# Optimization experiments

Measured on AMD Instinct MI355X. Metric: run time of the kernel, lower is better.

The kernel has to match this reference:

```python
"""One post-norm (DeepNorm) hybrid decoder layer with a gated parallel token-mixing sublayer and a squared-ReLU MLP.

Mixing sublayer (Griffin-style gated parallel merge):
  h = x (post-norm residual stream, already normalised by the previous layer's LayerNorm)
  proj = h @ w_in  -> columns split into: [dilated-attention q/k/v for 3 head groups | differential-attention q1,q2,k1,k2,v | two D-wide gate pre-activations]
  branch A: LongNet dilated causal sliding-window attention, head groups with (window, dilation) = (128,1),(512,4),(2048,16); keys gathered by stride;
            the groups' outputs for each head slot are combined with weights proportional to their softmax denominators; projected to D by w_proj_a
  branch B: causal differential attention (softmax(q1k1) - lambda*softmax(q2k2)) V, per-head RMSNorm, *(1-lambda_init); projected to D by w_proj_b
  both branches add a shared T5 relative-position bias (32 log buckets, one table for all heads of both mixers)
  merged = sigmoid(g_A)*y_A + sigmoid(g_B)*y_B ; mix = merged @ w_out
  x1 = LayerNorm(alpha*x + mix)
Channel sublayer: y = LayerNorm(alpha*x1 + relu(x1 @ w_mlp1)^2 @ w_mlp2)

Inputs: x (BATCH, SEQ, D_MODEL) float32 plus per-layer parameters (leading DEPTH axis) and the shared bias table.
Output: (BATCH, SEQ, D_MODEL).
"""
import math
import jax, jax.numpy as jnp
from jax import lax
import numpy as np

D_MODEL = 1024
BATCH = 4
SEQ = 8192
DEPTH = 1

HEAD_DIM = 64
DIL_PAIRS = ((128, 1), (512, 4), (2048, 16))
N_GROUPS = len(DIL_PAIRS)
H_A = 8
H_B = 8
DV_B = 2 * HEAD_DIM
D_FF = 4 * D_MODEL
NUM_BUCKETS = 32
T5_MAX_DISTANCE = 128
BLK = 128
LN_EPS = 1e-5
NEG_INF = -1e30
H_TOTAL = N_GROUPS * H_A + H_B
W_A_OUT = H_A * HEAD_DIM
W_B_OUT = H_B * DV_B
COLS_A = 3 * N_GROUPS * H_A * HEAD_DIM
COLS_B_QK = 4 * H_B * HEAD_DIM
COLS_B = COLS_B_QK + H_B * DV_B
COLS_GATE = 2 * D_MODEL
COLS_IN = COLS_A + COLS_B + COLS_GATE
DEEPNORM_ALPHA = (2.0 * DEPTH) ** 0.25
DEEPNORM_BETA = (8.0 * DEPTH) ** -0.25


def t5_bucket(dist):
    """Causal T5 bucketing of non-negative query-key token distances."""
    n = jnp.maximum(dist, 0)
    max_exact = NUM_BUCKETS // 2
    nf = jnp.maximum(n, 1).astype(jnp.float32)
    large = max_exact + (jnp.log(nf / max_exact) / math.log(T5_MAX_DISTANCE / max_exact)
                         * (NUM_BUCKETS - max_exact)).astype(jnp.int32)
    large = jnp.minimum(large, NUM_BUCKETS - 1)
    return jnp.where(n < max_exact, n, large)


def layer_norm(x, g, b):
    xf = x.astype(jnp.float32)
    mu = jnp.mean(xf, axis=-1, keepdims=True)
    var = jnp.mean(jnp.square(xf - mu), axis=-1, keepdims=True)
    return ((xf - mu) * lax.rsqrt(var + LN_EPS) * g + b).astype(x.dtype)


def rms_norm(x, g):
    xf = x.astype(jnp.float32)
    return xf * lax.rsqrt(jnp.mean(jnp.square(xf), axis=-1, keepdims=True) + LN_EPS) * g


def dilated_group_attention(q, k, v, bias_table, dil, n_steps):
    """Causal dilated sliding window: query t attends t, t-d, ..., t-n_steps*d.
    q,k,v: (B,S,H,dh); bias_table: (NUM_BUCKETS,H).
    Returns normalised outputs (B,S,H,dh) and log softmax denominators (B,S,H)."""
    B, S, H, dh = q.shape
    L = S // dil
    nb = -(-L // BLK)
    Lp = nb * BLK

    def to_blocks(t):
        t = t.reshape(B, L, dil, H, dh).transpose(0, 2, 1, 3, 4)
        t = jnp.pad(t, ((0, 0), (0, 0), (0, Lp - L), (0, 0), (0, 0)))
        return t.reshape(B, dil, nb, BLK, H, dh)

    def with_prev(t):
        prev = jnp.pad(t, ((0, 0), (0, 0), (1, 0), (0, 0), (0, 0), (0, 0)))[:, :, :-1]
        return jnp.concatenate([prev, t], axis=3)

    qb = to_blocks(q * (HEAD_DIM ** -0.5))
    kw = with_prev(to_blocks(k))
    vw = with_prev(to_blocks(v))
    s = jnp.einsum('brnqhd,brnkhd->brnhqk', qb, kw).astype(jnp.float32)

    qi = jnp.arange(BLK)[:, None]
    ki = jnp.arange(2 * BLK)[None, :]
    steps = BLK + qi - ki
    bias = bias_table[t5_bucket(steps * dil)].astype(jnp.float32).transpose(2, 0, 1)
    in_band = (steps >= 0) & (steps <= n_steps)
    first_ok = (jnp.arange(nb)[:, None, None] > 0) | (ki >= BLK)[None]
    valid = in_band[None] & first_ok
    s = jnp.where(valid[None, None, :, None], s + bias, NEG_INF)

    m = jnp.max(s, axis=-1, keepdims=True)
    p = jnp.exp(s - m)
    den = jnp.sum(p, axis=-1, keepdims=True)
    o = jnp.einsum('brnhqk,brnkhd->brnqhd', p, vw) / jnp.moveaxis(den, 3, 4)
    lse = jnp.moveaxis((m + jnp.log(den))[..., 0], 3, 4)

    o = o.reshape(B, dil, Lp, H, dh)[:, :, :L].transpose(0, 2, 1, 3, 4).reshape(B, S, H, dh)
    lse = lse.reshape(B, dil, Lp, H)[:, :, :L].transpose(0, 2, 1, 3).reshape(B, S, H)
    return o, lse


def diff_attention(q1, q2, k1, k2, v, bias_table, lam):
    """Causal differential attention swept over 128-query blocks.
    q*,k*: (B,S,H,dh); v: (B,S,H,2dh); bias_table: (NUM_BUCKETS,H); lam: scalar."""
    B, S, H, dh = q1.shape
    nb = S // BLK
    kpos = jnp.arange(S)
    scale = HEAD_DIM ** -0.5

    def block(n):
        qpos = n * BLK + jnp.arange(BLK)
        dist = qpos[:, None] - kpos[None, :]
        bias = bias_table[t5_bucket(dist)].astype(jnp.float32).transpose(2, 0, 1)
        causal = dist >= 0

        def attn_map(qf, kf):
            qb = lax.dynamic_slice_in_dim(qf, n * BLK, BLK, axis=1)
            s = jnp.einsum('bqhd,bkhd->bhqk', qb, kf).astype(jnp.float32) * scale + bias
            return jax.nn.softmax(jnp.where(causal, s, NEG_INF), axis=-1)

        a = attn_map(q1, k1) - lam * attn_map(q2, k2)
        return jnp.einsum('bhqk,bkhe->bqhe', a, v)

    out = lax.map(block, jnp.arange(nb))
    return out.transpose(1, 0, 2, 3, 4).reshape(B, S, H, DV_B)


def mixing_sublayer(h, w_in, b_gate, lq1, lk1, lq2, lk2, subln_g, rel_bias,
                    w_proj_a, w_proj_b, w_out, layer_idx):
    B, S, D = h.shape
    proj = h @ w_in

    pa = proj[..., :COLS_A].reshape(B, S, 3, N_GROUPS, H_A, HEAD_DIM)
    outs, lses = [], []
    for g, (win, dil) in enumerate(DIL_PAIRS):
        o, l = dilated_group_attention(pa[:, :, 0, g], pa[:, :, 1, g], pa[:, :, 2, g],
                                       rel_bias[:, g * H_A:(g + 1) * H_A], dil, win // dil)
        outs.append(o)
        lses.append(l)
    wts = jax.nn.softmax(jnp.stack(lses), axis=0)
    o_a = jnp.sum(wts[..., None] * jnp.stack(outs), axis=0)
    y_a = o_a.reshape(B, S, W_A_OUT).astype(h.dtype) @ w_proj_a

    pb = proj[..., COLS_A:COLS_A + COLS_B]
    qk = pb[..., :COLS_B_QK].reshape(B, S, 4, H_B, HEAD_DIM)
    v_b = pb[..., COLS_B_QK:].reshape(B, S, H_B, DV_B)
    lam_init = 0.8 - 0.6 * math.exp(-0.3 * layer_idx)
    lam = (jnp.exp(jnp.sum(lq1.astype(jnp.float32) * lk1.astype(jnp.float32)))
           - jnp.exp(jnp.sum(lq2.astype(jnp.float32) * lk2.astype(jnp.float32))) + lam_init)
    o_b = diff_attention(qk[:, :, 0], qk[:, :, 1], qk[:, :, 2], qk[:, :, 3], v_b,
                         rel_bias[:, N_GROUPS * H_A:], lam)
    o_b = rms_norm(o_b, subln_g) * (1.0 - lam_init)
    y_b = o_b.reshape(B, S, W_B_OUT).astype(h.dtype) @ w_proj_b

    gates = jax.nn.sigmoid(proj[..., COLS_A + COLS_B:] + b_gate).reshape(B, S, 2, D)
    return (gates[:, :, 0] * y_a + gates[:, :, 1] * y_b) @ w_out


def setup_inputs(seed: int = 0) -> dict:
    key = jax.random.key(seed)
    ks = jax.random.split(key, 20)
    nrm = jax.random.normal
    beta = DEEPNORM_BETA
    col_scale = np.ones((COLS_IN,), dtype=np.float32)
    col_scale[2 * N_GROUPS * H_A * HEAD_DIM:COLS_A] = beta
    col_scale[COLS_A + COLS_B_QK:COLS_A + COLS_B] = beta
    return {
        "x": nrm(ks[0], (BATCH, SEQ, D_MODEL), jnp.float32),
        "w_in": nrm(ks[1], (DEPTH, D_MODEL, COLS_IN), jnp.float32) * (D_MODEL ** -0.5) * jnp.asarray(col_scale),
        "b_gate": 0.1 * nrm(ks[2], (DEPTH, COLS_GATE), jnp.float32),
        "lambda_q1": 0.1 * nrm(ks[3], (DEPTH, HEAD_DIM), jnp.float32),
        "lambda_k1": 0.1 * nrm(ks[4], (DEPTH, HEAD_DIM), jnp.float32),
        "lambda_q2": 0.1 * nrm(ks[5], (DEPTH, HEAD_DIM), jnp.float32),
        "lambda_k2": 0.1 * nrm(ks[6], (DEPTH, HEAD_DIM), jnp.float32),
        "subln_g": 1.0 + 0.05 * nrm(ks[7], (DEPTH, DV_B), jnp.float32),
        "rel_bias": 0.1 * nrm(ks[8], (NUM_BUCKETS, H_TOTAL), jnp.float32),
        "w_proj_a": nrm(ks[9], (DEPTH, W_A_OUT, D_MODEL), jnp.float32) * beta * (W_A_OUT ** -0.5),
        "w_proj_b": nrm(ks[10], (DEPTH, W_B_OUT, D_MODEL), jnp.float32) * beta * (W_B_OUT ** -0.5),
        "w_out": nrm(ks[11], (DEPTH, D_MODEL, D_MODEL), jnp.float32) * beta * (D_MODEL ** -0.5),
        "ln1_g": 1.0 + 0.05 * nrm(ks[12], (DEPTH, D_MODEL), jnp.float32),
        "ln1_b": 0.02 * nrm(ks[13], (DEPTH, D_MODEL), jnp.float32),
        "ln2_g": 1.0 + 0.05 * nrm(ks[14], (DEPTH, D_MODEL), jnp.float32),
        "ln2_b": 0.02 * nrm(ks[15], (DEPTH, D_MODEL), jnp.float32),
        "w_mlp1": nrm(ks[16], (DEPTH, D_MODEL, D_FF), jnp.float32) * beta * (D_MODEL ** -0.5),
        "w_mlp2": nrm(ks[17], (DEPTH, D_FF, D_MODEL), jnp.float32) * beta * (D_FF ** -0.5),
    }


def reference(x, w_in, b_gate, lambda_q1, lambda_k1, lambda_q2, lambda_k2, subln_g, rel_bias,
              w_proj_a, w_proj_b, w_out, ln1_g, ln1_b, ln2_g, ln2_b, w_mlp1, w_mlp2):
    h = x
    for l in range(DEPTH):
        mix = mixing_sublayer(h, w_in[l], b_gate[l], lambda_q1[l], lambda_k1[l], lambda_q2[l],
                              lambda_k2[l], subln_g[l], rel_bias, w_proj_a[l], w_proj_b[l],
                              w_out[l], l)
        h = layer_norm(DEEPNORM_ALPHA * h + mix, ln1_g[l], ln1_b[l])
        ff = jnp.square(jax.nn.relu(h @ w_mlp1[l])) @ w_mlp2[l]
        h = layer_norm(DEEPNORM_ALPHA * h + ff, ln2_g[l], ln2_b[l])
    return h
```

## Files before the change

kernel.hip:

```cpp
#include <hip/hip_runtime.h>
#include <hip/hip_cooperative_groups.h>
#include <cstdio>
#include <cstdint>
namespace cg = cooperative_groups;
namespace pg8 {
#define PG8_LAS __attribute__((address_space(3)))
typedef unsigned short bf16_t;
typedef short bf16x8 __attribute__((ext_vector_type(8)));
typedef float f32x4 __attribute__((ext_vector_type(4)));
typedef unsigned u32x4 __attribute__((ext_vector_type(4)));
constexpr int BM = 256, BK = 64, HALF = 128, HTB = HALF * BK * 2  , STAGE_BYTES = 8 * HTB, NXCD = 8, WGM = 8;

__host__ __device__ __forceinline__ int lds_byte(int r, int c) { const int st = (r >> 4) * 2 + (c >> 5), rr = r & 15, cc = c & 31, ob = rr * 64 + cc * 2; return st * 1024 + (ob ^ (((ob >> 9) & 1) << 5)); }
__host__ __device__ __forceinline__ void stage_rc(int b, int& R, int& C) { const int st = b / 1024, sb = b % 1024, swz = sb ^ (((sb >> 9) & 1) << 5); R = (st >> 1) * 16 + swz / 64; C = (st & 1) * 32 + (swz % 64) / 2; }
__host__ __device__ __forceinline__ int perm32(int rho) { const int n = rho >> 4, i = rho & 15; return 8 * (i >> 2) + 4 * n + (i & 3); }

struct Unit { int pm, pn; };
struct Gemm { const bf16_t* A; const bf16_t* Bt; int M, N, K; };

struct StaticOrder {
    int nM, nN, nwg, G, c;
    __host__ __device__ void init(int M, int N, int G_, int c_) { nM = M / BM; nN = N / BM; nwg = nM * nN; G = G_; c = c_; }
    __host__ __device__ bool next(int i, Unit& u) const {
        const long L = (long)i * G + c; if (L >= nwg) return false;
// ... 481 lines not shown
  asm volatile("s_waitcnt lgkmcnt(0)\n\ts_barrier":::"memory");
  __builtin_amdgcn_sched_barrier(0);
  #undef DMA_K
  #undef DMA_V
  #undef CMASK
  #undef START
  #undef RESC
  #undef ROT
}
constexpr int ATTN_LDS_BYTES=LDS_BYTES;
#undef SBAR
#undef WAIT_BAR
}
constexpr int SEQ = 8192, DMODEL = 1024, M = 4 * SEQ, FF = 4096, COLS_A = 4608, COLS_B2 = 5120;
constexpr float LN_EPS = 1e-5f, LOG2E = 1.4426950408889634f;
constexpr float DN_ALPHA = 1.189207115002721f;
constexpr size_t MiB = 1u << 20;
constexpr size_t WS_WIN = 0, WS_WPA = 19 * MiB, WS_WPB = 20 * MiB, WS_WO = 22 * MiB, WS_W1 = 24 * MiB, WS_W2 = 32 * MiB;
constexpr size_t WS_R1 = 40 * MiB;
constexpr size_t WS_R2 = 328 * MiB;
constexpr size_t WS_OG = WS_R2, WS_LSE = WS_R2 + 96 * MiB;
constexpr size_t WS_XB = 427 * MiB;
constexpr size_t WS_OA = WS_R1, WS_QB = WS_R1 + 32 * MiB, WS_O1 = WS_R1 + 224 * MiB, WS_O2 = WS_R2;
constexpr size_t WS_OB = WS_R1 + 32 * MiB, WS_GATES = WS_R1 + 96 * MiB, WS_TMP = WS_R1 + 224 * MiB, WS_MERGED = WS_XB;
constexpr size_t WS_Z = WS_R1, WS_X1B = WS_XB, WS_H = WS_R1 + 128 * MiB, WS_CTL = 496 * MiB, CTL_BYTES = 16384, WS_END = 497 * MiB;
constexpr int RING_BYTES = 131072, LDS_BYTES = 147456;

#define GAS __attribute__((address_space(1)))
#define LAS __attribute__((address_space(3)))
typedef unsigned short bf16;
typedef unsigned v4u __attribute__((ext_vector_type(4)));
typedef unsigned v2u __attribute__((ext_vector_type(2)));
typedef float f32x4 __attribute__((ext_vector_type(4)));
typedef float f32x16 __attribute__((ext_vector_type(16)));
typedef short bf16x8 __attribute__((ext_vector_type(8)));
typedef short s16x4 __attribute__((ext_vector_type(4)));
#define LDS_WAIT() asm volatile("s_waitcnt lgkmcnt(0)" ::: "memory")
__device__ __forceinline__ unsigned f2bf(float f) { unsigned u = __builtin_bit_cast(unsigned, f); return (u + 0x7fffu + ((u >> 16) & 1u)) >> 16; }
__device__ __forceinline__ unsigned pk2(float lo, float hi) { return f2bf(lo) | (f2bf(hi) << 16); }
__device__ __forceinline__ float blo(unsigned w) { return __uint_as_float(w << 16); }
__device__ __forceinline__ float bhi(unsigned w) { return __uint_as_float(w & 0xffff0000u); }
__device__ __forceinline__ float wave_sum(float v) {
#pragma unroll
    for (int o = 1; o < 64; o <<= 1) v += __shfl_xor(v, o);
    return v;
}
__device__ __forceinline__ int t5_bucket(int n) {
    if (n < 16) return n;
    const float v = logf((float)n / 16.0f) / 2.0794415416798357f * 16.0f;
    int l = 16 + (int)v; return l > 31 ? 31 : l;
}
__device__ __forceinline__ void p0_transpose_item(const float* W, int K, int N, bf16* WT, LAS float* scr, int item, int lane) {
    const int nblk = N / 32, kb = item / nblk, nb = item % nblk, k0 = 64 * kb, n0 = 32 * nb;
#pragma unroll 8
    for (int i = 0; i < 32; ++i) { const int kk = 2 * i + (lane >> 5); scr[kk * 33 + (lane & 31)] = W[(size_t)(k0 + kk) * N + n0 + (lane & 31)]; }
    LDS_WAIT(); asm volatile("" ::: "memory");
    const int c = lane & 7;
#pragma unroll
    for (int j = 0; j < 4; ++j) { const int n = (lane >> 3) + 8 * j; const LAS float* s = scr + (8 * c) * 33 + n;
        v4u o; o.x = pk2(s[0 * 33], s[1 * 33]); o.y = pk2(s[2 * 33], s[3 * 33]); o.z = pk2(s[4 * 33], s[5 * 33]); o.w = pk2(s[6 * 33], s[7 * 33]);
        *(v4u*)(WT + (size_t)(n0 + n) * K + k0 + 8 * c) = o; }
    LDS_WAIT(); asm volatile("" ::: "memory");
}

namespace attn_a {
constexpr int KP = 144, VP = 192, LDS_KS = 0, LDS_VS = 384 * KP, LDS_TAB = 384 * KP + 384 * VP;
typedef __attribute__((address_space(3))) const char* lds_cptr;
typedef short v4i16_t __attribute__((ext_vector_type(4)));
__device__ __forceinline__ s16x4 vtr(lds_cptr p) { return __builtin_bit_cast(s16x4, __builtin_amdgcn_ds_read_tr16_b64_v4i16((__attribute__((address_space(3))) v4i16_t*)p)); }
typedef float f32x2_t __attribute__((ext_vector_type(2))); typedef __bf16 bf16x2_t __attribute__((ext_vector_type(2)));
__device__ __forceinline__ unsigned cvtpk(float lo, float hi) { f32x2_t v = {lo, hi}; bf16x2_t b = __builtin_convertvector(v, bf16x2_t); return __builtin_bit_cast(unsigned, b); }
__device__ __forceinline__ void unit(int g, int h, int blk, const bf16* qa, const bf16* ka, const bf16* va, bf16* og, float* lse, const float* rel_bias, LAS unsigned char* lds) {
    const int tid = threadIdx.x, lane = tid & 63, r32 = lane & 31, hi = lane >> 5; const int wid = __builtin_amdgcn_readfirstlane(tid >> 6);
    const int sh = 2 * g, Lm1 = (SEQ >> sh) - 1, p0 = blk * 256;
    const bool first = ((p0 & Lm1) == 0);
    const size_t gofs = (size_t)g * ((size_t)M * 512);
    const bf16* kg = ka + gofs + h * 64; const bf16* vg = va + gofs + h * 64;
#pragma unroll
    for (int it = 0; it < 6; ++it) { const int idx = it * 512 + tid, row = idx >> 3, ch = idx & 7; const long prow = (long)p0 - 128 + row;
        v4u kv4 = {0u, 0u, 0u, 0u}, vv4 = {0u, 0u, 0u, 0u};
        if (!(first && row < 128)) { kv4 = *(const v4u*)(kg + prow * 512 + ch * 8); vv4 = *(const v4u*)(vg + prow * 512 + ch * 8); }
        *(LAS v4u*)(lds + LDS_KS + row * KP + ch * 16) = kv4; *(LAS v4u*)(lds + LDS_VS + row * VP + ch * 16) = vv4; }
    LAS float* tab = (LAS float*)(lds + LDS_TAB);
    if (tid < 129) tab[tid] = rel_bias[t5_bucket(tid << sh) * 32 + g * 8 + h] * LOG2E;
    bf16x8 qr[4];
    { const bf16* qrow = qa + gofs + (size_t)(p0 + wid * 32 + r32) * 512 + h * 64 + hi * 8;
#pragma unroll
      for (int d0 = 0; d0 < 4; ++d0) qr[d0] = *(const bf16x8*)(qrow + d0 * 16); }
    __syncthreads();
    f32x16 S[5];
    { const LAS unsigned char* kb = lds + LDS_KS + (wid * 32 + r32) * KP + hi * 16;
#pragma unroll
      for (int c = 0; c < 5; ++c) { f32x16 a = {};
#pragma unroll
          for (int d0 = 0; d0 < 4; ++d0) { const bf16x8 kf = *(const LAS bf16x8*)(kb + c * 32 * KP + d0 * 32); a = __builtin_amdgcn_mfma_f32_32x32x16_bf16(kf, qr[d0], a, 0, 0, 0); }
          S[c] = a; } }
    float mx = -1e30f;
#pragma unroll
    for (int c = 0; c < 5; ++c)
#pragma unroll
        for (int i = 0; i < 16; ++i) { const int cr = (i & 3) + 8 * (i >> 2) + 4 * hi; const int steps = r32 + 128 - 32 * c - cr;
            bool valid = (steps >= 0) && (steps <= 128); if (first) valid = valid && (wid * 32 + 32 * c + cr >= 128);
            const int si = steps < 0 ? 0 : (steps > 128 ? 128 : steps);
            const float v = valid ? S[c][i] + tab[si] : -1e30f; S[c][i] = v; mx = fmaxf(mx, v); }
    mx = fmaxf(mx, __shfl_xor(mx, 32));
    float l = 0.f;
#pragma unroll
    for (int c = 0; c < 5; ++c)
#pragma unroll
        for (int i = 0; i < 16; ++i) { const float p = __builtin_amdgcn_exp2f(S[c][i] - mx); S[c][i] = p; l += p; }
    l += __shfl_xor(l, 32);
    f32x16 O[2]; O[0] = f32x16{}; O[1] = f32x16{};
    { const lds_cptr vb = (lds_cptr)(lds + LDS_VS) + (wid * 32 + 4 * hi + ((lane & 15) >> 2)) * VP + ((lane >> 4) & 1) * 32 + (lane & 3) * 8;
#pragma unroll
      for (int c = 0; c < 5; ++c)
#pragma unroll
          for (int s = 0; s < 2; ++s) { v4u pw; pw.x = cvtpk(S[c][8 * s], S[c][8 * s + 1]); pw.y = cvtpk(S[c][8 * s + 2], S[c][8 * s + 3]); pw.z = cvtpk(S[c][8 * s + 4], S[c][8 * s + 5]); pw.w = cvtpk(S[c][8 * s + 6], S[c][8 * s + 7]);
              const bf16x8 pk = __builtin_bit_cast(bf16x8, pw);
#pragma unroll
              for (int db = 0; db < 2; ++db) { const s16x4 lo = vtr(vb + (c * 32 + 16 * s) * VP + db * 64), h4 = vtr(vb + (c * 32 + 16 * s + 8) * VP + db * 64);
                  const bf16x8 vf = (bf16x8){lo[0], lo[1], lo[2], lo[3], h4[0], h4[1], h4[2], h4[3]};
                  O[db] = __builtin_amdgcn_mfma_f32_32x32x16_bf16(vf, pk, O[db], 0, 0, 0); } } }
    const float rl = 1.0f / l;
    const int p = p0 + wid * 32 + r32, bb = p >> 13, pp = p & 8191, rr = pp >> (13 - sh), ii = pp & Lm1; const int tok = (bb << 13) + (ii << sh) + rr;
    bf16* orow = og + gofs + (size_t)tok * 512 + h * 64 + 4 * hi;
#pragma unroll
    for (int db = 0; db < 2; ++db)
#pragma unroll
        for (int k4 = 0; k4 < 4; ++k4) { v2u w; w.x = cvtpk(O[db][4 * k4] * rl, O[db][4 * k4 + 1] * rl); w.y = cvtpk(O[db][4 * k4 + 2] * rl, O[db][4 * k4 + 3] * rl);
            *(v2u*)(orow + 32 * db + 8 * k4) = w; }
    if (hi == 0) lse[(size_t)g * ((size_t)M * 8) + (size_t)tok * 8 + h] = mx + __builtin_amdgcn_logf(l);
    __syncthreads();
}
}
namespace attn_b2 {
constexpr int KBUF = 8192, VBUF = 16384, NKS = 4, NVS = 5, L_K = 0, L_V = NKS * KBUF, L_END = NKS * KBUF + NVS * VBUF;
typedef __attribute__((address_space(3))) const char* lds_cptr;
using attn_a::vtr; using attn_a::cvtpk;
__device__ __forceinline__ void glds16(const void* gsrc, unsigned lds_dst) { unsigned keep;
    asm volatile("s_mov_b32 %0, m0\n\ts_mov_b32 m0, %2\n\ts_nop 0\n\tglobal_load_lds_dwordx4 %1, off\n\ts_mov_b32 m0, %0" : "=&s"(keep) : "v"(gsrc), "s"(lds_dst) : "memory"); }
template <int THR> __device__ __forceinline__ void unit(int qb, const bf16* Q, const bf16* K, const bf16* V, bf16* O, attn_body::lds_fptr tab, LAS unsigned char* lds) {
    const int tid = threadIdx.x, lane = tid & 63, r32 = lane & 31, hi = lane >> 5; const int wid = __builtin_amdgcn_readfirstlane(tid >> 6);
    const int q0 = qb * 256, NT = 4 * qb + 4, qrel = wid * 32 + r32;
    const unsigned lds0 = (unsigned)(uintptr_t)lds;
    const int krow = 8 * wid + (lane >> 3), kc = (lane & 7) ^ ((krow >> 1) & 7);
    const bf16* ksrc = K + krow * 64 + kc * 8;
    const int vrow0 = 8 * wid + (lane >> 4), vrow1 = vrow0 + 4, vc0 = (lane & 15) ^ ((vrow0 & 3) << 2), vc1 = (lane & 15) ^ ((vrow1 & 3) << 2);
    const bf16* vsrc0 = V + vrow0 * 128 + vc0 * 8; const bf16* vsrc1 = V + vrow1 * 128 + vc1 * 8;
    const unsigned kdst = lds0 + L_K + wid * 1024, vdst = lds0 + L_V + wid * 2048;
#define B2_DMA(tile, ks, vs) do { const int tt_ = (tile) < NT ? (tile) : NT - 1; \
        glds16(ksrc + (size_t)tt_ * 4096, (unsigned)__builtin_amdgcn_readfirstlane(kdst + (ks) * KBUF)); \
        glds16(vsrc0 + (size_t)tt_ * 8192, (unsigned)__builtin_amdgcn_readfirstlane(vdst + (vs) * VBUF)); \
        glds16(vsrc1 + (size_t)tt_ * 8192, (unsigned)__builtin_amdgcn_readfirstlane(vdst + (vs) * VBUF + 1024)); } while (0)
#define B2_WAITBAR(n) asm volatile("s_waitcnt vmcnt(" #n ") lgkmcnt(0)\n\ts_barrier" ::: "memory")
    B2_DMA(0, 0, 0); B2_DMA(1, 1, 1); B2_DMA(2, 2, 2);
    bf16x8 qr[4];
    { const bf16* qrow = Q + (size_t)(q0 + qrel) * 64 + hi * 8;
#pragma unroll
      for (int d0 = 0; d0 < 4; ++d0) qr[d0] = *(const bf16x8*)(qrow + d0 * 16); }
    asm volatile("s_waitcnt vmcnt(0)" ::: "memory");
    B2_WAITBAR(0);
    float m = 0.f, l = 0.f;
    f32x16 negm = f32x16{};
    f32x16 Oa[4]; Oa[0] = f32x16{}; Oa[1] = f32x16{}; Oa[2] = f32x16{}; Oa[3] = f32x16{};
    bf16x8 pk[4];
    const int sw = (r32 >> 1) & 7;
    int aK[4];
#pragma unroll
    for (int d0 = 0; d0 < 4; ++d0) aK[d0] = L_K + r32 * 128 + (((2 * d0 + hi) ^ sw) << 4);
    const int q4 = (lane & 15) >> 2, blk = (lane >> 4) & 1, p = lane & 3;
    int aV[4];
#pragma unroll
    for (int db = 0; db < 4; ++db) aV[db] = L_V + (4 * hi + q4) * 256 + ((((db ^ q4) << 2) + blk * 2 + (p >> 1)) << 4) + (p & 1) * 8;
    const lds_cptr L3 = (lds_cptr)lds;
    int ks = 0, vs = 0;
#define B2_PV(vslot) do { const int vo_ = (vslot) * VBUF; \
_Pragma("unroll") \
        for (int s = 0; s < 4; ++s) \
_Pragma("unroll") \
            for (int db = 0; db < 4; ++db) { const s16x4 lo = vtr(L3 + aV[db] + vo_ + s * 4096), h4 = vtr(L3 + aV[db] + vo_ + s * 4096 + 2048); \
                const bf16x8 vf = (bf16x8){lo[0], lo[1], lo[2], lo[3], h4[0], h4[1], h4[2], h4[3]}; \
                Oa[db] = __builtin_amdgcn_mfma_f32_32x32x16_bf16(vf, pk[s], Oa[db], 0, 0, 0); } } while (0)
#define MX3(a, b, c) __builtin_fmaxf(__builtin_fmaxf((a), (b)), (c))
#define B2_STEP(t, HASPREV) do { \
        { const int k3 = (ks + 3) & 3; int v3 = vs + 3; v3 = v3 >= NVS ? v3 - NVS : v3; B2_DMA((t) + 3, k3, v3); } \
        f32x16 p0 = negm, p1 = negm; \
_Pragma("unroll") \
        for (int d0 = 0; d0 < 4; ++d0) { const bf16x8 kf0 = *(const LAS bf16x8*)(lds + aK[d0] + ks * KBUF), kf1 = *(const LAS bf16x8*)(lds + aK[d0] + ks * KBUF + 4096); \
            p0 = __builtin_amdgcn_mfma_f32_32x32x16_bf16(kf0, qr[d0], p0, 0, 0, 0); p1 = __builtin_amdgcn_mfma_f32_32x32x16_bf16(kf1, qr[d0], p1, 0, 0, 0); } \
        if ((t) >= NT - 6) attn_body::bmask(p0, p1, (t) - (NT - 4), qrel, hi, tab); \
        float ra = MX3(p0[0], p0[1], p1[0]), rb = MX3(p0[2], p0[3], p1[1]); ra = MX3(ra, p1[2], p1[3]); \
_Pragma("unroll") \
        for (int i = 4; i < 16; i += 4) { ra = MX3(ra, p0[i], p0[i + 1]); rb = MX3(rb, p0[i + 2], p0[i + 3]); ra = MX3(ra, p1[i], p1[i + 1]); rb = MX3(rb, p1[i + 2], p1[i + 3]); } \
        float rm = fmaxf(ra, rb); rm = fmaxf(rm, __shfl_xor(rm, 32)); \
        const bool resc = !(HASPREV) || __any(rm > (float)THR); \
        float al = 1.f; \
        if (resc) { const float dl = (HASPREV) ? fmaxf(rm, 0.f) : rm; m += dl; if (HASPREV) { al = __builtin_amdgcn_exp2f(-dl); l *= al; } \
_Pragma("unroll") \
            for (int i = 0; i < 16; ++i) { p0[i] -= dl; p1[i] -= dl; negm[i] = -m; } } \
        float sum = 0.f; \
_Pragma("unroll") \
        for (int i = 0; i < 16; ++i) { p0[i] = __builtin_amdgcn_exp2f(p0[i]); p1[i] = __builtin_amdgcn_exp2f(p1[i]); sum += p0[i] + p1[i]; } \
        l += sum; \
        if (HASPREV) { const int vp_ = vs == 0 ? NVS - 1 : vs - 1; B2_PV(vp_); } \
        if (resc) { \
_Pragma("unroll") \
            for (int db = 0; db < 4; ++db) \
_Pragma("unroll") \
                for (int i = 0; i < 16; ++i) Oa[db][i] *= al; } \
_Pragma("unroll") \
        for (int s = 0; s < 2; ++s) { v4u w0, w1; \
            w0.x = cvtpk(p0[8 * s], p0[8 * s + 1]); w0.y = cvtpk(p0[8 * s + 2], p0[8 * s + 3]); w0.z = cvtpk(p0[8 * s + 4], p0[8 * s + 5]); w0.w = cvtpk(p0[8 * s + 6], p0[8 * s + 7]); \
            w1.x = cvtpk(p1[8 * s], p1[8 * s + 1]); w1.y = cvtpk(p1[8 * s + 2], p1[8 * s + 3]); w1.z = cvtpk(p1[8 * s + 4], p1[8 * s + 5]); w1.w = cvtpk(p1[8 * s + 6], p1[8 * s + 7]); \
            pk[s] = __builtin_bit_cast(bf16x8, w0); pk[2 + s] = __builtin_bit_cast(bf16x8, w1); } \
        ks = (ks + 1) & 3; vs = vs + 1 == NVS ? 0 : vs + 1; \
        B2_WAITBAR(6); \
    } while (0)
    B2_STEP(0, false);
    for (int t = 1; t < NT; ++t) B2_STEP(t, true);
    { const int vp_ = vs == 0 ? NVS - 1 : vs - 1; B2_PV(vp_); }
#undef B2_STEP
#undef MX3
#undef B2_PV
#undef B2_DMA
    l += __shfl_xor(l, 32);
    const float rl = 1.0f / l;
    bf16* orow = O + (size_t)(q0 + qrel) * 1024 + 4 * hi;
#pragma unroll
    for (int db = 0; db < 4; ++db)
#pragma unroll
        for (int k4 = 0; k4 < 4; ++k4) { v2u w; w.x = cvtpk(Oa[db][4 * k4] * rl, Oa[db][4 * k4 + 1] * rl); w.y = cvtpk(Oa[db][4 * k4 + 2] * rl, Oa[db][4 * k4 + 3] * rl);
            *(v2u*)(orow + 32 * db + 8 * k4) = w; }
    B2_WAITBAR(0);
#undef B2_WAITBAR
}
}

#define XB_TMO      128
#define XB_XCNT(j)  (256  + 64 * (j))
#define XB_XSUB(j)  (1280 + 64 * (j))
#define XB_XGEN(j)  (2304 + 64 * (j))
#define XB_TOP      3328
#define XB_TOPGEN   3392
#define XCD_BAR_WORDS 3456
#define XB_SPIN_CAP (1u << 18)

__device__ __forceinline__ unsigned xb_ld(unsigned* p)              { return __hip_atomic_load(p, __ATOMIC_RELAXED, __HIP_MEMORY_SCOPE_AGENT); }
__device__ __forceinline__ unsigned xb_add(unsigned* p, unsigned v) { return __hip_atomic_fetch_add(p, v, __ATOMIC_RELAXED, __HIP_MEMORY_SCOPE_AGENT); }
__device__ __forceinline__ unsigned xb_xcc_id() { return (unsigned)__builtin_amdgcn_s_getreg((3 << 11) | 20) & 0xFu; }
#define XB_SPIN(cond, bar) do { unsigned _sp = 0; while (cond) { __builtin_amdgcn_s_sleep(1); \
    if ((++_sp & 255u) == 0u) { if (xb_ld(&(bar)[XB_TMO])) break; if (_sp > XB_SPIN_CAP) { atomicAdd(&(bar)[XB_TMO], 1u); break; } } } } while (0)

struct XcdBarrier {
    unsigned* bar; unsigned x;
    volatile LAS unsigned* st;
};

__device__ __forceinline__ XcdBarrier xcd_barrier_post(unsigned* bar, volatile LAS unsigned* st) {
    XcdBarrier b; b.bar = bar; b.x = xb_xcc_id(); b.st = st;
    if (threadIdx.x == 0) (void)xb_add(&bar[XB_XCNT(b.x)], 1u);
    return b;
}
__device__ __forceinline__ void xcd_barrier_complete(unsigned* bar, unsigned x, unsigned& nloc, unsigned& nx) {
    const unsigned G = gridDim.x * gridDim.y * gridDim.z;
    unsigned sum, cnt, mine, sp = 0u;
    for (;;) {
        sum = 0u; cnt = 0u; mine = 0u;
#pragma unroll
        for (unsigned j = 0; j < 16; ++j) { const unsigned c = xb_ld(&bar[XB_XCNT(j)]); sum += c; cnt += (c > 0u) ? 1u : 0u; mine = (j == x) ? c : mine; }
        if (sum == G) break;
        __builtin_amdgcn_s_sleep(1);
        if ((++sp & 255u) == 0u) { if (xb_ld(&bar[XB_TMO])) break; if (sp > XB_SPIN_CAP) { atomicAdd(&bar[XB_TMO], 1u); break; } }
    }
    nloc = mine > 0u ? mine : 1u; nx = cnt > 0u ? cnt : 1u;
}

__device__ __forceinline__ void xcd_barrier(const XcdBarrier& b) {
    asm volatile("s_waitcnt vmcnt(0)" ::: "memory");
    __syncthreads();
    if (threadIdx.x == 0) {
        unsigned* bar = b.bar;
        __builtin_amdgcn_s_waitcnt(0);
        unsigned nloc = b.st[0], nx = b.st[1];
        if (nloc == 0u) { xcd_barrier_complete(bar, b.x, nloc, nx); b.st[0] = nloc; b.st[1] = nx; }
        const unsigned old = xb_add(&bar[XB_XSUB(b.x)], 1u);
        const unsigned gen = old / nloc;
        if (old + 1u == (gen + 1u) * nloc) {
            __builtin_amdgcn_fence(__ATOMIC_RELEASE, "agent");
            asm volatile("s_waitcnt vmcnt(0)" ::: "memory");
            const unsigned og = xb_add(&bar[XB_TOP], 1u);
            const unsigned tg = og / nx;
            if (og + 1u == (tg + 1u) * nx) xb_add(&bar[XB_TOPGEN], 1u);
            else XB_SPIN(xb_ld(&bar[XB_TOPGEN]) == tg, bar);
            __builtin_amdgcn_fence(__ATOMIC_ACQUIRE, "agent");
            xb_add(&bar[XB_XGEN(b.x)], 1u);
            asm volatile("s_waitcnt vmcnt(0)" ::: "memory");
        } else {
            XB_SPIN(xb_ld(&bar[XB_XGEN(b.x)]) == gen, bar);
            __builtin_amdgcn_fence(__ATOMIC_ACQUIRE, "agent");
            asm volatile("s_waitcnt vmcnt(0)" ::: "memory");
        }
    }
    __syncthreads();
}
// ... 24 lines not shown
            for (int j = 0; j < 4; ++j) { v[r][j] = v[r][j] - mean; s2 += (v[r][j].x * v[r][j].x + v[r][j].y * v[r][j].y) + (v[r][j].z * v[r][j].z + v[r][j].w * v[r][j].w); }
            rstd[r] = 1.f / sqrtf(wave_sum(s2) * (1.f / 1024.f) + LN_EPS); }
#pragma unroll
        for (int r = 0; r < 2; ++r) { const size_t m = (size_t)(m0 + r * ngw); f32x4* fo = (f32x4*)(fout + m * 1024) + lane;
#pragma unroll
            for (int j = 0; j < 4; ++j) { v[r][j] = v[r][j] * rstd[r] * gv[j] + bv[j]; fo[64 * j] = v[r][j]; }
            if (bout) { v2u* bo = (v2u*)(bout + m * 1024) + lane;
#pragma unroll
                for (int j = 0; j < 4; ++j) { v2u w; w.x = pk2(v[r][j].x, v[r][j].y); w.y = pk2(v[r][j].z, v[r][j].w); bo[64 * j] = w; } } }
    }
}

__global__ void __launch_bounds__(512, 2) fwd_mega(Args args) {
    extern __shared__ __attribute__((aligned(16))) unsigned char lds[];
    cg::grid_group grid = cg::this_grid();
    LAS unsigned char* L = (LAS unsigned char*)lds;
    volatile LAS unsigned* bst = (volatile LAS unsigned*)(L + LDS_BYTES - 16);
    if (threadIdx.x < 2) bst[threadIdx.x] = 0u;
    __syncthreads();
    const XcdBarrier xbar = xcd_barrier_post((unsigned*)(args.ws + WS_CTL), bst);
    grid.sync();
#define TIDS const int tid = threadIdx.x, lane = tid & 63, wave = __builtin_amdgcn_readfirstlane(tid >> 6); (void)tid; (void)lane; (void)wave
#define GRIDV const int G = gridDim.x, bx = blockIdx.x, vcu = (bx & 7) * (G >> 3) + (bx >> 3); (void)vcu
#define WSP(name, off) bf16* name = (bf16*)(args.ws + (off))
#define IN(k) (args.ph_lo <= (k) && (k) < args.ph_hi)
#define SEAM(k) do { if (IN(k) && IN((k) + 1)) xcd_barrier(xbar); } while (0)

    if (IN(0)) {
        TIDS; GRIDV; const int gw = vcu * 8 + wave, ngw = G * 8; const float* x = args.in[0];
        WSP(WinT, WS_WIN); WSP(WpaT, WS_WPA); WSP(WpbT, WS_WPB); WSP(WoT, WS_WO); WSP(W1T, WS_W1); WSP(W2T, WS_W2); WSP(XB, WS_XB);
        LAS float* scr = (LAS float*)(L + wave * 16384);
        constexpr int I_IN = 16 * 304, I_PA = 8 * 32, I_PB = 16 * 32, I_O = 16 * 32, I_1 = 16 * 128, I_2 = 64 * 32;
        constexpr int NITEMS = I_IN + I_PA + I_PB + I_O + I_1 + I_2;
        for (int it = gw; it < NITEMS; it += ngw) {
            int r = it;
            if (r < I_IN) { p0_transpose_item(args.in[1], 1024, 9728, WinT, scr, r, lane); continue; } r -= I_IN;
            if (r < I_PA) { p0_transpose_item(args.in[9], 512, 1024, WpaT, scr, r, lane); continue; } r -= I_PA;
            if (r < I_PB) { p0_transpose_item(args.in[10], 1024, 1024, WpbT, scr, r, lane); continue; } r -= I_PB;
            if (r < I_O) { p0_transpose_item(args.in[11], 1024, 1024, WoT, scr, r, lane); continue; } r -= I_O;
            if (r < I_1) { p0_transpose_item(args.in[16], 1024, 4096, W1T, scr, r, lane); continue; } r -= I_1;
            p0_transpose_item(args.in[17], 4096, 1024, W2T, scr, r, lane);
        }
        for (int m = gw; m < M; m += ngw) {
            const f32x4* xr = (const f32x4*)(x + (size_t)m * 1024) + lane; v2u* bo = (v2u*)(XB + (size_t)m * 1024) + lane;
#pragma unroll
            for (int j = 0; j < 4; ++j) { const f32x4 v = xr[64 * j]; v2u w; w.x = pk2(v.x, v.y); w.y = pk2(v.z, v.w); bo[64 * j] = w; }
        }
    }
    SEAM(0);
    if (IN(1)) {
        GRIDV; WSP(XB, WS_XB); WSP(WinT, WS_WIN); WSP(QA, WS_R1);
        pg8::Gemm g{XB, WinT, M, COLS_A, 1024}; pg8::StaticOrder S; S.init(M, COLS_A, G, bx);
        pg8::EpiA E{QA};
        pg8::gemm_phase<pg8::EpiA, pg8::StaticOrder, true, true>(L, g, S, E);
    }
    SEAM(1);
    if (IN(2)) {
        GRIDV; WSP(QA, WS_R1); WSP(OG, WS_OG); float* LSE = (float*)(args.ws + WS_LSE);
        const bf16* KA = QA + (size_t)3 * M * 512; const bf16* VA = KA + (size_t)3 * M * 512;
        for (int u = vcu; u < 3072; u += G) attn_a::unit(u >> 10, (u >> 7) & 7, u & 127, QA, KA, VA, OG, LSE, args.in[8], L);
    }
    SEAM(2);
    if (IN(3)) {
        { TIDS; GRIDV; const int gw = vcu * 8 + wave, ngw = G * 8; WSP(OG, WS_OG); const float* LSE = (const float*)(args.ws + WS_LSE); WSP(OA, WS_OA);
          for (int m = gw; m < M; m += ngw) {
            { const int hh = lane >> 3; float l0 = LSE[(size_t)m * 8 + hh], l1 = LSE[(size_t)M * 8 + (size_t)m * 8 + hh], l2 = LSE[(size_t)2 * M * 8 + (size_t)m * 8 + hh];
              const float mx = fmaxf(l0, fmaxf(l1, l2)); float w0 = exp2f(l0 - mx), w1 = exp2f(l1 - mx), w2 = exp2f(l2 - mx); const float rs = 1.f / (w0 + w1 + w2); w0 *= rs; w1 *= rs; w2 *= rs;
              const v4u a = *(const v4u*)(OG + (size_t)m * 512 + lane * 8), b = *(const v4u*)(OG + (size_t)M * 512 + (size_t)m * 512 + lane * 8), c = *(const v4u*)(OG + (size_t)2 * M * 512 + (size_t)m * 512 + lane * 8);
              v4u o;
              o.x = pk2(w0 * blo(a.x) + w1 * blo(b.x) + w2 * blo(c.x), w0 * bhi(a.x) + w1 * bhi(b.x) + w2 * bhi(c.x));
              o.y = pk2(w0 * blo(a.y) + w1 * blo(b.y) + w2 * blo(c.y), w0 * bhi(a.y) + w1 * bhi(b.y) + w2 * bhi(c.y));
              o.z = pk2(w0 * blo(a.z) + w1 * blo(b.z) + w2 * blo(c.z), w0 * bhi(a.z) + w1 * bhi(b.z) + w2 * bhi(c.z));
              o.w = pk2(w0 * blo(a.w) + w1 * blo(b.w) + w2 * blo(c.w), w0 * bhi(a.w) + w1 * bhi(b.w) + w2 * bhi(c.w));
              *(v4u*)(OA + (size_t)m * 512 + lane * 8) = o; }
          } }
        GRIDV; WSP(XB, WS_XB); WSP(WinT, WS_WIN); WSP(QB, WS_QB);
        pg8::Gemm g{XB, WinT + (size_t)COLS_A * 1024, M, 3072, 1024}; pg8::StaticOrder S; S.init(M, 3072, G, bx);
        pg8::EpiB E{QB};
        pg8::gemm_phase<pg8::EpiB, pg8::StaticOrder, true, true>(L, g, S, E);
    }
    SEAM(3);
    if (IN(4)) {
        TIDS; GRIDV; WSP(QB, WS_QB); WSP(O1, WS_O1); WSP(O2, WS_O2);
        LAS float* btab = (LAS float*)(L + 116736);
        const float* rb = args.in[8];
        for (int i = tid; i < 8 * 640; i += 512) { const int hh = i / 640, d = i - hh * 640 - 255;
            btab[i] = d < 0 ? -INFINITY : (d < 128 ? (rb[t5_bucket(d) * 32 + 24 + hh] - rb[31 * 32 + 24 + hh]) * LOG2E : 0.f); }
        __syncthreads();
        const bf16* KB = QB + (size_t)M * 1024; const bf16* VB = KB + (size_t)M * 1024;
        for (int i = 0; i < 8; ++i) {
            const int sq = (vcu >> 3) * 2 + (i >> 2), k = i & 3, s = vcu & 7;
            const int qb = (k == 0) ? s : (k == 1) ? 15 - s : (k == 2) ? 16 + s : 31 - s;
            const int mp = sq & 1, hh = (sq >> 1) & 7, bb = sq >> 4;
            const size_t rb0 = (size_t)bb * SEQ * 1024;
            const size_t qk0 = (size_t)((bb * 16 + mp * 8 + hh) * SEQ) * 64, v0 = (size_t)((bb * 8 + hh) * SEQ) * 128;
            attn_b2::unit<8>(qb, QB + qk0, KB + qk0, VB + v0, (mp ? O2 : O1) + rb0 + hh * 128, (attn_body::lds_fptr)(btab + hh * 640), L);
        }
    }
    SEAM(4);
    if (IN(5)) {
        { TIDS; GRIDV; const int gw = vcu * 8 + wave, ngw = G * 8; WSP(O1, WS_O1); WSP(O2, WS_O2); WSP(OB, WS_OB);
          const float d1 = wave_sum(args.in[3][lane] * args.in[4][lane]), d2 = wave_sum(args.in[5][lane] * args.in[6][lane]);
          const float lam = expf(d1) - expf(d2) + 0.2f;
          const float* sg = args.in[7] + (lane & 7) * 16;
          float gsc[16];
#pragma unroll
          for (int e = 0; e < 16; ++e) gsc[e] = sg[e] * 0.8f;
          for (int m = gw; m < M; m += ngw) {
            { const v4u a0 = *(const v4u*)(O1 + (size_t)m * 1024 + lane * 16), a1 = *(const v4u*)(O1 + (size_t)m * 1024 + lane * 16 + 8);
              const v4u b0 = *(const v4u*)(O2 + (size_t)m * 1024 + lane * 16), b1 = *(const v4u*)(O2 + (size_t)m * 1024 + lane * 16 + 8);
              float d[16];
              d[0] = blo(a0.x) - lam * blo(b0.x); d[1] = bhi(a0.x) - lam * bhi(b0.x); d[2] = blo(a0.y) - lam * blo(b0.y); d[3] = bhi(a0.y) - lam * bhi(b0.y);
              d[4] = blo(a0.z) - lam * blo(b0.z); d[5] = bhi(a0.z) - lam * bhi(b0.z); d[6] = blo(a0.w) - lam * blo(b0.w); d[7] = bhi(a0.w) - lam * bhi(b0.w);
              d[8] = blo(a1.x) - lam * blo(b1.x); d[9] = bhi(a1.x) - lam * bhi(b1.x); d[10] = blo(a1.y) - lam * blo(b1.y); d[11] = bhi(a1.y) - lam * bhi(b1.y);
              d[12] = blo(a1.z) - lam * blo(b1.z); d[13] = bhi(a1.z) - lam * bhi(b1.z); d[14] = blo(a1.w) - lam * blo(b1.w); d[15] = bhi(a1.w) - lam * bhi(b1.w);
              float ss = 0.f;
#pragma unroll
              for (int e = 0; e < 16; ++e) ss += d[e] * d[e];
              ss += __shfl_xor(ss, 1); ss += __shfl_xor(ss, 2); ss += __shfl_xor(ss, 4);
              const float rn = 1.f / sqrtf(ss * (1.f / 128.f) + LN_EPS);
              v4u o0, o1;
              o0.x = pk2(d[0] * rn * gsc[0], d[1] * rn * gsc[1]); o0.y = pk2(d[2] * rn * gsc[2], d[3] * rn * gsc[3]); o0.z = pk2(d[4] * rn * gsc[4], d[5] * rn * gsc[5]); o0.w = pk2(d[6] * rn * gsc[6], d[7] * rn * gsc[7]);
              o1.x = pk2(d[8] * rn * gsc[8], d[9] * rn * gsc[9]); o1.y = pk2(d[10] * rn * gsc[10], d[11] * rn * gsc[11]); o1.z = pk2(d[12] * rn * gsc[12], d[13] * rn * gsc[13]); o1.w = pk2(d[14] * rn * gsc[14], d[15] * rn * gsc[15]);
              *(v4u*)(OB + (size_t)m * 1024 + lane * 16) = o0; *(v4u*)(OB + (size_t)m * 1024 + lane * 16 + 8) = o1; }
          } }
        GRIDV; WSP(XB, WS_XB); WSP(WinT, WS_WIN); WSP(GATES, WS_GATES);
        pg8::Gemm g{XB, WinT + (size_t)7680 * 1024, M, 2048, 1024}; pg8::StaticOrder S; S.init(M, 2048, G, bx);
        pg8::EpiSig E{GATES, args.in[2]};
        pg8::gemm_phase<pg8::EpiSig, pg8::StaticOrder, true, true>(L, g, S, E);
    }
    SEAM(5);
    if (IN(6)) {
        GRIDV; WSP(OA, WS_OA); WSP(OB, WS_OB); WSP(WpaT, WS_WPA); WSP(WpbT, WS_WPB); WSP(TMP, WS_TMP); WSP(MERGED, WS_MERGED); WSP(GATES, WS_GATES);
        { pg8::Gemm g{OA, WpaT, M, 1024, 512}; pg8::StaticOrder S; S.init(M, 1024, G, bx);
          pg8::EpiGate<false> E{GATES, nullptr, TMP};
          pg8::gemm_phase<pg8::EpiGate<false>, pg8::StaticOrder, true, true>(L, g, S, E); }
        { pg8::Gemm g{OB, WpbT, M, 1024, 1024}; pg8::StaticOrder S; S.init(M, 1024, G, bx);
          pg8::EpiGate<true> E{GATES + 1024, TMP, MERGED};
          pg8::gemm_phase<pg8::EpiGate<true>, pg8::StaticOrder, true, true>(L, g, S, E); }
    }
    SEAM(6);
    if (IN(7)) {
        GRIDV; WSP(MERGED, WS_MERGED); WSP(WoT, WS_WO); const float* x = args.in[0]; float* Z = (float*)(args.ws + WS_Z);
        pg8::Gemm g{MERGED, WoT, M, 1024, 1024}; pg8::StaticOrder S; S.init(M, 1024, G, bx);
        pg8::EpiZ E{x, Z, DN_ALPHA};
        pg8::gemm_phase<pg8::EpiZ, pg8::StaticOrder, true, true>(L, g, S, E);
    }
    SEAM(7);
    if (IN(8)) { TIDS; GRIDV; WSP(X1B, WS_X1B); float* Z = (float*)(args.ws + WS_Z); ln_rows(Z, Z, X1B, args.in[12], args.in[13], vcu * 8 + wave, G * 8, lane); }
    SEAM(8);
    if (IN(9)) {
        GRIDV; WSP(X1B, WS_X1B); WSP(W1T, WS_W1); WSP(HB, WS_H);
        pg8::Gemm g{X1B, W1T, M, FF, 1024}; pg8::StaticOrder S; S.init(M, FF, G, bx);
        pg8::EpiRelu2 E{HB};
        pg8::gemm_phase<pg8::EpiRelu2, pg8::StaticOrder, true, true>(L, g, S, E);
    }
    SEAM(9);
    if (IN(10)) {
        GRIDV; WSP(HB, WS_H); WSP(W2T, WS_W2);
        pg8::Gemm g{HB, W2T, M, 1024, FF}; pg8::StaticOrder S; S.init(M, 1024, G, bx);
        float* Z = (float*)(args.ws + WS_Z); pg8::EpiZ E{Z, Z, DN_ALPHA};
        pg8::gemm_phase<pg8::EpiZ, pg8::StaticOrder, true, true>(L, g, S, E);
    }
    SEAM(10);
    if (IN(11)) { TIDS; GRIDV; const float* Z = (const float*)(args.ws + WS_Z); ln_rows(Z, args.out, nullptr, args.in[14], args.in[15], vcu * 8 + wave, G * 8, lane); }
#undef IN
#undef SEAM
// ... 27 lines not shown
```

Before: 2.678 ms.

## Process two key tiles per step in differential attention and simplify dilated-attention masking

The differential-attention inner loop now handles two 128-key tiles per iteration, with one shared max/rescale decision and one barrier per pair. The V buffers drop from 5 to 4 and now share slot indices with K, which frees LDS, so the bias table moves to a lower offset. The dilated-attention kernel builds a padded bias table with -inf outside the window, which replaces per-element validity checks with a plain table add, and a separate mask is applied only for the first block. This cuts barriers, bookkeeping and branchy masking, but removes the software-pipelined overlap of PV with the next QK and the extra prefetch depth, and uses more registers.

```diff
diff --git a/kernel.hip b/kernel.hip
--- a/kernel.hip
+++ b/kernel.hip
@@ -587,7 +587,7 @@
         if (!(first && row < 128)) { kv4 = *(const v4u*)(kg + prow * 512 + ch * 8); vv4 = *(const v4u*)(vg + prow * 512 + ch * 8); }
         *(LAS v4u*)(lds + LDS_KS + row * KP + ch * 16) = kv4; *(LAS v4u*)(lds + LDS_VS + row * VP + ch * 16) = vv4; }
     LAS float* tab = (LAS float*)(lds + LDS_TAB);
-    if (tid < 129) tab[tid] = rel_bias[t5_bucket(tid << sh) * 32 + g * 8 + h] * LOG2E;
+    if (tid < 192) { const int st = tid - 32; tab[tid] = (st >= 0 && st <= 128) ? rel_bias[t5_bucket(st << sh) * 32 + g * 8 + h] * LOG2E : -INFINITY; }
     bf16x8 qr[4];
     { const bf16* qrow = qa + gofs + (size_t)(p0 + wid * 32 + r32) * 512 + h * 64 + hi * 8;
 #pragma unroll
@@ -600,14 +600,21 @@
 #pragma unroll
           for (int d0 = 0; d0 < 4; ++d0) { const bf16x8 kf = *(const LAS bf16x8*)(kb + c * 32 * KP + d0 * 32); a = __builtin_amdgcn_mfma_f32_32x32x16_bf16(kf, qr[d0], a, 0, 0, 0); }
           S[c] = a; } }
-    float mx = -1e30f;
-#pragma unroll
-    for (int c = 0; c < 5; ++c)
-#pragma unroll
-        for (int i = 0; i < 16; ++i) { const int cr = (i & 3) + 8 * (i >> 2) + 4 * hi; const int steps = r32 + 128 - 32 * c - cr;
-            bool valid = (steps >= 0) && (steps <= 128); if (first) valid = valid && (wid * 32 + 32 * c + cr >= 128);
-            const int si = steps < 0 ? 0 : (steps > 128 ? 128 : steps);
-            const float v = valid ? S[c][i] + tab[si] : -1e30f; S[c][i] = v; mx = fmaxf(mx, v); }
+    float mx = -INFINITY;
+    { const LAS float* tp = tab + (r32 - 4 * hi + 5);
+#pragma unroll
+      for (int c = 0; c < 5; ++c)
+#pragma unroll
+          for (int i = 0; i < 16; ++i) S[c][i] += tp[155 - 32 * c - ((i & 3) + 8 * (i >> 2))];
+      if (first) {
+#pragma unroll
+          for (int c = 0; c < 5; ++c)
+#pragma unroll
+              for (int i = 0; i < 16; ++i) { const int cr = (i & 3) + 8 * (i >> 2) + 4 * hi; if (wid * 32 + 32 * c + cr < 128) S[c][i] = -INFINITY; } }
+#pragma unroll
+      for (int c = 0; c < 5; ++c)
+#pragma unroll
+          for (int i = 0; i < 16; i += 2) mx = fmaxf(fmaxf(mx, S[c][i]), S[c][i + 1]); }
     mx = fmaxf(mx, __shfl_xor(mx, 32));
     float l = 0.f;
 #pragma unroll
@@ -639,7 +646,7 @@
 }
 }
 namespace attn_b2 {
-constexpr int KBUF = 8192, VBUF = 16384, NKS = 4, NVS = 5, L_K = 0, L_V = NKS * KBUF, L_END = NKS * KBUF + NVS * VBUF;
+constexpr int KBUF = 8192, VBUF = 16384, NKS = 4, NVS = 4, L_K = 0, L_V = NKS * KBUF, L_END = NKS * KBUF + NVS * VBUF;
 typedef __attribute__((address_space(3))) const char* lds_cptr;
 using attn_a::vtr; using attn_a::cvtpk;
 __device__ __forceinline__ void glds16(const void* gsrc, unsigned lds_dst) { unsigned keep;
@@ -658,7 +665,7 @@
         glds16(vsrc0 + (size_t)tt_ * 8192, (unsigned)__builtin_amdgcn_readfirstlane(vdst + (vs) * VBUF)); \
         glds16(vsrc1 + (size_t)tt_ * 8192, (unsigned)__builtin_amdgcn_readfirstlane(vdst + (vs) * VBUF + 1024)); } while (0)
 #define B2_WAITBAR(n) asm volatile("s_waitcnt vmcnt(" #n ") lgkmcnt(0)\n\ts_barrier" ::: "memory")
-    B2_DMA(0, 0, 0); B2_DMA(1, 1, 1); B2_DMA(2, 2, 2);
+    B2_DMA(0, 0, 0); B2_DMA(1, 1, 1);
     bf16x8 qr[4];
     { const bf16* qrow = Q + (size_t)(q0 + qrel) * 64 + hi * 8;
 #pragma unroll
@@ -668,7 +675,6 @@
     float m = 0.f, l = 0.f;
     f32x16 negm = f32x16{};
     f32x16 Oa[4]; Oa[0] = f32x16{}; Oa[1] = f32x16{}; Oa[2] = f32x16{}; Oa[3] = f32x16{};
-    bf16x8 pk[4];
     const int sw = (r32 >> 1) & 7;
     int aK[4];
 #pragma unroll
@@ -678,53 +684,61 @@
 #pragma unroll
     for (int db = 0; db < 4; ++db) aV[db] = L_V + (4 * hi + q4) * 256 + ((((db ^ q4) << 2) + blk * 2 + (p >> 1)) << 4) + (p & 1) * 8;
     const lds_cptr L3 = (lds_cptr)lds;
-    int ks = 0, vs = 0;
-#define B2_PV(vslot) do { const int vo_ = (vslot) * VBUF; \
+#define MX3(a, b, c) __builtin_fmaxf(__builtin_fmaxf((a), (b)), (c))
+#define B2_PV(vslot, PK0) do { const int vo_ = (vslot) * VBUF; \
 _Pragma("unroll") \
         for (int s = 0; s < 4; ++s) \
 _Pragma("unroll") \
             for (int db = 0; db < 4; ++db) { const s16x4 lo = vtr(L3 + aV[db] + vo_ + s * 4096), h4 = vtr(L3 + aV[db] + vo_ + s * 4096 + 2048); \
                 const bf16x8 vf = (bf16x8){lo[0], lo[1], lo[2], lo[3], h4[0], h4[1], h4[2], h4[3]}; \
-                Oa[db] = __builtin_amdgcn_mfma_f32_32x32x16_bf16(vf, pk[s], Oa[db], 0, 0, 0); } } while (0)
-#define MX3(a, b, c) __builtin_fmaxf(__builtin_fmaxf((a), (b)), (c))
-#define B2_STEP(t, HASPREV) do { \
-        { const int k3 = (ks + 3) & 3; int v3 = vs + 3; v3 = v3 >= NVS ? v3 - NVS : v3; B2_DMA((t) + 3, k3, v3); } \
-        f32x16 p0 = negm, p1 = negm; \
+                Oa[db] = __builtin_amdgcn_mfma_f32_32x32x16_bf16(vf, pk[(PK0) + s], Oa[db], 0, 0, 0); } } while (0)
+#define B2_PACK(P0, P1, PK0) do { \
 _Pragma("unroll") \
-        for (int d0 = 0; d0 < 4; ++d0) { const bf16x8 kf0 = *(const LAS bf16x8*)(lds + aK[d0] + ks * KBUF), kf1 = *(const LAS bf16x8*)(lds + aK[d0] + ks * KBUF + 4096); \
-            p0 = __builtin_amdgcn_mfma_f32_32x32x16_bf16(kf0, qr[d0], p0, 0, 0, 0); p1 = __builtin_amdgcn_mfma_f32_32x32x16_bf16(kf1, qr[d0], p1, 0, 0, 0); } \
-        if ((t) >= NT - 6) attn_body::bmask(p0, p1, (t) - (NT - 4), qrel, hi, tab); \
+        for (int s = 0; s < 2; ++s) { v4u w0, w1; \
+            w0.x = cvtpk(P0[8 * s], P0[8 * s + 1]); w0.y = cvtpk(P0[8 * s + 2], P0[8 * s + 3]); w0.z = cvtpk(P0[8 * s + 4], P0[8 * s + 5]); w0.w = cvtpk(P0[8 * s + 6], P0[8 * s + 7]); \
+            w1.x = cvtpk(P1[8 * s], P1[8 * s + 1]); w1.y = cvtpk(P1[8 * s + 2], P1[8 * s + 3]); w1.z = cvtpk(P1[8 * s + 4], P1[8 * s + 5]); w1.w = cvtpk(P1[8 * s + 6], P1[8 * s + 7]); \
+            pk[(PK0) + s] = __builtin_bit_cast(bf16x8, w0); pk[(PK0) + 2 + s] = __builtin_bit_cast(bf16x8, w1); } } while (0)
+    bf16x8 pk[8];
+#define B2_STEP2(t, FIRST) do { \
+        const int sa = (t) & 2;                                          \
+        B2_DMA((t) + 2, (sa + 2) & 3, (sa + 2) & 3); B2_DMA((t) + 3, (sa + 3) & 3, (sa + 3) & 3); \
+        f32x16 p0 = negm, p1 = negm, p2 = negm, p3 = negm; \
+_Pragma("unroll") \
+        for (int d0 = 0; d0 < 4; ++d0) { \
+            const bf16x8 ka0 = *(const LAS bf16x8*)(lds + aK[d0] + sa * KBUF), ka1 = *(const LAS bf16x8*)(lds + aK[d0] + sa * KBUF + 4096); \
+            const bf16x8 kb0 = *(const LAS bf16x8*)(lds + aK[d0] + sa * KBUF + KBUF), kb1 = *(const LAS bf16x8*)(lds + aK[d0] + sa * KBUF + KBUF + 4096); \
+            p0 = __builtin_amdgcn_mfma_f32_32x32x16_bf16(ka0, qr[d0], p0, 0, 0, 0); p1 = __builtin_amdgcn_mfma_f32_32x32x16_bf16(ka1, qr[d0], p1, 0, 0, 0); \
+            p2 = __builtin_amdgcn_mfma_f32_32x32x16_bf16(kb0, qr[d0], p2, 0, 0, 0); p3 = __builtin_amdgcn_mfma_f32_32x32x16_bf16(kb1, qr[d0], p3, 0, 0, 0); } \
+        if ((t) >= NT - 6) { attn_body::bmask(p0, p1, (t) - (NT - 4), qrel, hi, tab); attn_body::bmask(p2, p3, (t) + 1 - (NT - 4), qrel, hi, tab); } \
         float ra = MX3(p0[0], p0[1], p1[0]), rb = MX3(p0[2], p0[3], p1[1]); ra = MX3(ra, p1[2], p1[3]); \
+        float rc = MX3(p2[0], p2[1], p3[0]), rd = MX3(p2[2], p2[3], p3[1]); rc = MX3(rc, p3[2], p3[3]); \
 _Pragma("unroll") \
-        for (int i = 4; i < 16; i += 4) { ra = MX3(ra, p0[i], p0[i + 1]); rb = MX3(rb, p0[i + 2], p0[i + 3]); ra = MX3(ra, p1[i], p1[i + 1]); rb = MX3(rb, p1[i + 2], p1[i + 3]); } \
-        float rm = fmaxf(ra, rb); rm = fmaxf(rm, __shfl_xor(rm, 32)); \
-        const bool resc = !(HASPREV) || __any(rm > (float)THR); \
-        float al = 1.f; \
-        if (resc) { const float dl = (HASPREV) ? fmaxf(rm, 0.f) : rm; m += dl; if (HASPREV) { al = __builtin_amdgcn_exp2f(-dl); l *= al; } \
+        for (int i = 4; i < 16; i += 4) { ra = MX3(ra, p0[i], p0[i + 1]); rb = MX3(rb, p0[i + 2], p0[i + 3]); ra = MX3(ra, p1[i], p1[i + 1]); rb = MX3(rb, p1[i + 2], p1[i + 3]); \
+                                          rc = MX3(rc, p2[i], p2[i + 1]); rd = MX3(rd, p2[i + 2], p2[i + 3]); rc = MX3(rc, p3[i], p3[i + 1]); rd = MX3(rd, p3[i + 2], p3[i + 3]); } \
+        float rm = fmaxf(fmaxf(ra, rb), fmaxf(rc, rd)); rm = fmaxf(rm, __shfl_xor(rm, 32)); \
+        if ((FIRST) || __any(rm > (float)THR)) { const float dl = (FIRST) ? rm : fmaxf(rm, 0.f); m += dl; \
+            if (!(FIRST)) { const float al = __builtin_amdgcn_exp2f(-dl); l *= al; \
 _Pragma("unroll") \
-            for (int i = 0; i < 16; ++i) { p0[i] -= dl; p1[i] -= dl; negm[i] = -m; } } \
-        float sum = 0.f; \
+                for (int db = 0; db < 4; ++db) \
+_Pragma("unroll") \
+                    for (int i = 0; i < 16; ++i) Oa[db][i] *= al; } \
+_Pragma("unroll") \
+            for (int i = 0; i < 16; ++i) { p0[i] -= dl; p1[i] -= dl; p2[i] -= dl; p3[i] -= dl; negm[i] = -m; } } \
+        float sum = 0.f, sum2 = 0.f; \
 _Pragma("unroll") \
         for (int i = 0; i < 16; ++i) { p0[i] = __builtin_amdgcn_exp2f(p0[i]); p1[i] = __builtin_amdgcn_exp2f(p1[i]); sum += p0[i] + p1[i]; } \
-        l += sum; \
-        if (HASPREV) { const int vp_ = vs == 0 ? NVS - 1 : vs - 1; B2_PV(vp_); } \
-        if (resc) { \
+        B2_PACK(p0, p1, 0); \
 _Pragma("unroll") \
-            for (int db = 0; db < 4; ++db) \
-_Pragma("unroll") \
-                for (int i = 0; i < 16; ++i) Oa[db][i] *= al; } \
-_Pragma("unroll") \
-        for (int s = 0; s < 2; ++s) { v4u w0, w1; \
-            w0.x = cvtpk(p0[8 * s], p0[8 * s + 1]); w0.y = cvtpk(p0[8 * s + 2], p0[8 * s + 3]); w0.z = cvtpk(p0[8 * s + 4], p0[8 * s + 5]); w0.w = cvtpk(p0[8 * s + 6], p0[8 * s + 7]); \
-            w1.x = cvtpk(p1[8 * s], p1[8 * s + 1]); w1.y = cvtpk(p1[8 * s + 2], p1[8 * s + 3]); w1.z = cvtpk(p1[8 * s + 4], p1[8 * s + 5]); w1.w = cvtpk(p1[8 * s + 6], p1[8 * s + 7]); \
-            pk[s] = __builtin_bit_cast(bf16x8, w0); pk[2 + s] = __builtin_bit_cast(bf16x8, w1); } \
-        ks = (ks + 1) & 3; vs = vs + 1 == NVS ? 0 : vs + 1; \
-        B2_WAITBAR(6); \
+        for (int i = 0; i < 16; ++i) { p2[i] = __builtin_amdgcn_exp2f(p2[i]); p3[i] = __builtin_amdgcn_exp2f(p3[i]); sum2 += p2[i] + p3[i]; } \
+        l += sum + sum2; \
+        B2_PACK(p2, p3, 4); \
+        B2_PV(sa, 0); B2_PV(sa + 1, 4); \
+        B2_WAITBAR(0); \
     } while (0)
-    B2_STEP(0, false);
-    for (int t = 1; t < NT; ++t) B2_STEP(t, true);
-    { const int vp_ = vs == 0 ? NVS - 1 : vs - 1; B2_PV(vp_); }
-#undef B2_STEP
+    B2_STEP2(0, true);
+    for (int t = 2; t < NT; t += 2) B2_STEP2(t, false);
+#undef B2_STEP2
+#undef B2_PACK
 #undef MX3
 #undef B2_PV
 #undef B2_DMA
@@ -915,7 +929,7 @@
     SEAM(3);
     if (IN(4)) {
         TIDS; GRIDV; WSP(QB, WS_QB); WSP(O1, WS_O1); WSP(O2, WS_O2);
-        LAS float* btab = (LAS float*)(L + 116736);
+        LAS float* btab = (LAS float*)(L + 100352);
         const float* rb = args.in[8];
         for (int i = tid; i < 8 * 640; i += 512) { const int hh = i / 640, d = i - hh * 640 - 255;
             btab[i] = d < 0 ? -INFINITY : (d < 128 ? (rb[t5_bucket(d) * 32 + 24 + hh] - rb[31 * 32 + 24 + hh]) * LOG2E : 0.f); }
```

New measurement: 2.543 ms. -5.0%, faster.
